# Optimization experiments

Hardware: AMD Instinct MI355X
Metric: run time of the kernel (lower is better)

The kernel has to match this reference:

```python
"""Hybrid bidirectional encoder layer (parallel gated branches), applied to two request batches with the same weights.

Inputs:  x_prompt (BATCH, SEQ, D_MODEL), x_sample (DEC_BATCH, DEC_SEQ, D_MODEL), plus weights.
Outputs: (y_prompt (BATCH, SEQ, D_MODEL), y_sample (DEC_BATCH, DEC_SEQ, D_MODEL)).

Per layer:
  h = RMSNorm(x); z = h @ W_in  (one combined projection, columns split into
      [sgu_u | sgu_v | q | k | v | gate_A | gate_B])
  branch A: chunked spatial gating unit  u * (W_s[g] v_chunk + b[g])  (full 128x128 per group, bidirectional)
  branch B: banded windowed GQA (|i-j| <= 128) with QK-norm, T5 relative bias, per-head sink logit
  x = x + (sigmoid(gate_A) * A + sigmoid(gate_B) * B) @ W_o
  x = x + relu(RMSNorm(x) @ W1)^2 @ W2
"""
import math
import jax, jax.numpy as jnp
from jax import lax

D_MODEL = 1024
BATCH = 8
SEQ = 4096
DEPTH = 1
DEC_BATCH = 8
DEC_SEQ = 8192

CHUNK = 128
SGU_WIDTH = D_MODEL
SGU_GROUPS = 8
SGU_GROUP_DIM = SGU_WIDTH // SGU_GROUPS
N_HEADS = 8
N_KV_HEADS = 2
HEAD_DIM = D_MODEL // N_HEADS
Q_PER_KV = N_HEADS // N_KV_HEADS
WINDOW = 128
BLOCK = 128
N_BUCKETS = 32
MAX_DISTANCE = 128
D_FF = 4 * D_MODEL
EPS = 1e-6
NEG_INF = -1e30
SPLITS = [SGU_WIDTH,
          2 * SGU_WIDTH,
          2 * SGU_WIDTH + N_HEADS * HEAD_DIM,
          2 * SGU_WIDTH + (N_HEADS + N_KV_HEADS) * HEAD_DIM,
          2 * SGU_WIDTH + (N_HEADS + 2 * N_KV_HEADS) * HEAD_DIM,
          2 * SGU_WIDTH + (N_HEADS + 2 * N_KV_HEADS) * HEAD_DIM + D_MODEL]
IN_COLS = SPLITS[-1] + D_MODEL


def rms_norm(x, g):
    xf = x.astype(jnp.float32)
    y = xf * lax.rsqrt(jnp.mean(xf * xf, axis=-1, keepdims=True) + EPS)
    return (y * g.astype(jnp.float32)).astype(x.dtype)


def t5_bucket(rel):
    nb = N_BUCKETS // 2
    max_exact = nb // 2
    ret = jnp.where(rel > 0, nb, 0)
    n = jnp.abs(rel)
    nf = jnp.maximum(n, 1).astype(jnp.float32)
    large = max_exact + (jnp.log(nf / max_exact) / math.log(MAX_DISTANCE / max_exact)
                         * (nb - max_exact)).astype(jnp.int32)
    large = jnp.minimum(large, nb - 1)
    return ret + jnp.where(n < max_exact, n, large)


def sgu_mixer(u, v, g_norm, w_s, b_s):
    B, S, _ = u.shape
    u = jax.nn.gelu(u)
    v = rms_norm(jax.nn.gelu(v), g_norm)
    vc = v.reshape(B, S // CHUNK, CHUNK, SGU_GROUPS, SGU_GROUP_DIM)
    mixed = jnp.einsum('gpq,bnqgc->bnpgc', w_s, vc) + b_s.T[None, None, :, :, None]
    return u * mixed.reshape(B, S, SGU_WIDTH)


def band_blocks(t):
    B, S, K, D = t.shape
    nblk = S // BLOCK
    tp = jnp.pad(t, ((0, 0), (BLOCK, BLOCK), (0, 0), (0, 0))).reshape(B, nblk + 2, BLOCK, K, D)
    return jnp.concatenate([tp[:, :-2], tp[:, 1:-1], tp[:, 2:]], axis=2)


def window_attention(q, k, v, q_g, k_g, sink, rel_bias):
    B, S, _ = q.shape
    nblk = S // BLOCK
    q = rms_norm(q.reshape(B, S, N_HEADS, HEAD_DIM), q_g)
    k = rms_norm(k.reshape(B, S, N_KV_HEADS, HEAD_DIM), k_g)
    v = v.reshape(B, S, N_KV_HEADS, HEAD_DIM)
    qb = q.reshape(B, nblk, BLOCK, N_KV_HEADS, Q_PER_KV, HEAD_DIM)
    kb = band_blocks(k)
    vb = band_blocks(v)
    s = jnp.einsum('bnpkgd,bnrkd->bnkgpr', qb, kb).astype(jnp.float32) * (HEAD_DIM ** -0.5)
    p_idx = jnp.arange(BLOCK, dtype=jnp.int32)[:, None]
    r_idx = jnp.arange(3 * BLOCK, dtype=jnp.int32)[None, :]
    rel = r_idx - BLOCK - p_idx
    bias = rel_bias.astype(jnp.float32)[t5_bucket(rel)]
    bias = jnp.transpose(bias, (2, 0, 1)).reshape(N_KV_HEADS, Q_PER_KV, BLOCK, 3 * BLOCK)
    in_window = jnp.abs(rel) <= WINDOW
    key_pos = (jnp.arange(nblk, dtype=jnp.int32)[:, None] - 1) * BLOCK + r_idx
    in_range = (key_pos >= 0) & (key_pos < S)
    mask = in_window[None, :, :] & in_range[:, None, :]
    s = jnp.where(mask[None, :, None, None, :, :], s + bias[None, None], NEG_INF)
    sink_l = sink.astype(jnp.float32).reshape(N_KV_HEADS, Q_PER_KV)[None, None, :, :, None, None]
    m = jnp.maximum(jnp.max(s, axis=-1, keepdims=True), sink_l)
    e = jnp.exp(s - m)
    probs = e / (jnp.sum(e, axis=-1, keepdims=True) + jnp.exp(sink_l - m))
    o = jnp.einsum('bnkgpr,bnrkd->bnpkgd', probs.astype(vb.dtype), vb)
    return o.reshape(B, S, N_HEADS * HEAD_DIM)


def encoder_layer(x, rel_bias, norm1_g, w_in, sgu_g, w_s, b_s, q_g, k_g, sink, w_o,
                  norm2_g, w_ff1, w_ff2):
    h = rms_norm(x, norm1_g)
    z = h @ w_in
    u, v, q, k, vv, ga, gb = jnp.split(z, SPLITS, axis=-1)
    ya = sgu_mixer(u, v, sgu_g, w_s, b_s)
    yb = window_attention(q, k, vv, q_g, k_g, sink, rel_bias)
    merged = jax.nn.sigmoid(ga) * ya + jax.nn.sigmoid(gb) * yb
    x = x + merged @ w_o
    h2 = rms_norm(x, norm2_g)
    return x + jnp.square(jax.nn.relu(h2 @ w_ff1)) @ w_ff2


def setup_inputs(seed: int = 0) -> dict:
    key = jax.random.key(seed)
    ks = jax.random.split(key, 16)
    f32 = jnp.float32
    nrm = lambda k, shape, s: jax.random.normal(k, shape, f32) * s
    return {
        "x_prompt": nrm(ks[0], (BATCH, SEQ, D_MODEL), 1.0),
        "x_sample": nrm(ks[1], (DEC_BATCH, DEC_SEQ, D_MODEL), 1.0),
        "rel_bias": nrm(ks[2], (N_BUCKETS, N_HEADS), 0.5),
        "norm1_g": 1.0 + nrm(ks[3], (DEPTH, D_MODEL), 0.02),
        "w_in": nrm(ks[4], (DEPTH, D_MODEL, IN_COLS), D_MODEL ** -0.5),
        "sgu_norm_g": 1.0 + nrm(ks[5], (DEPTH, SGU_WIDTH), 0.02),
        "w_spatial": nrm(ks[6], (DEPTH, SGU_GROUPS, CHUNK, CHUNK), CHUNK ** -0.5),
        "b_spatial": 1.0 + nrm(ks[7], (DEPTH, SGU_GROUPS, CHUNK), 0.02),
        "q_norm_g": 1.0 + nrm(ks[8], (DEPTH, HEAD_DIM), 0.02),
        "k_norm_g": 1.0 + nrm(ks[9], (DEPTH, HEAD_DIM), 0.02),
        "sink_logit": nrm(ks[10], (DEPTH, N_HEADS), 0.5),
        "w_o": nrm(ks[11], (DEPTH, D_MODEL, D_MODEL), D_MODEL ** -0.5),
        "norm2_g": 1.0 + nrm(ks[12], (DEPTH, D_MODEL), 0.02),
        "w_ff1": nrm(ks[13], (DEPTH, D_MODEL, D_FF), D_MODEL ** -0.5),
        "w_ff2": nrm(ks[14], (DEPTH, D_FF, D_MODEL), D_FF ** -0.5),
    }


def reference(x_prompt, x_sample, rel_bias, norm1_g, w_in, sgu_norm_g, w_spatial, b_spatial,
              q_norm_g, k_norm_g, sink_logit, w_o, norm2_g, w_ff1, w_ff2):
    def trunk(x):
        for l in range(DEPTH):
            x = encoder_layer(x, rel_bias, norm1_g[l], w_in[l], sgu_norm_g[l], w_spatial[l],
                              b_spatial[l], q_norm_g[l], k_norm_g[l], sink_logit[l], w_o[l],
                              norm2_g[l], w_ff1[l], w_ff2[l])
        return x
    y_prompt = trunk(x_prompt)
    y_sample = trunk(x_sample)
    return (y_prompt, y_sample)
```

## Files before the change

### kernel.hip

```cpp
#include <hip/hip_runtime.h>
#include <hip/hip_cooperative_groups.h>
#include <cstdio>
namespace cg = cooperative_groups;

#define LAS __attribute__((address_space(3)))
typedef unsigned short bf16_t;
typedef short bf16x8 __attribute__((ext_vector_type(8)));
typedef float f32x4 __attribute__((ext_vector_type(4)));
typedef float f32x16 __attribute__((ext_vector_type(16)));
typedef unsigned u32x4 __attribute__((ext_vector_type(4)));
typedef unsigned u32x2 __attribute__((ext_vector_type(2)));

#ifndef PROBE_DUP
#define PROBE_DUP -1
#endif
#ifndef N_LAUNCHES
#define N_LAUNCHES 1
#endif

constexpr int MP = 8 * 4096, MS = 8 * 8192, MTOK = MP + MS;
constexpr int DM = 1024, NIN = 5632, DFF = 4096;
constexpr float EPS = 1e-6f;
constexpr float LOG2E = 1.4426950408889634f;
constexpr size_t MiB = 1u << 20;
constexpr size_t WS_WT = 0, WS_WOT = 12 * MiB, WS_W1T = 14 * MiB, WS_W2T = 22 * MiB;
constexpr size_t WS_Q = 32 * MiB;
constexpr size_t WS_U = 224 * MiB;
constexpr size_t WS_SA = 416 * MiB, WS_SB = 608 * MiB;
constexpr size_t WS_K = 800 * MiB;
constexpr size_t WS_VT = 848 * MiB;
constexpr size_t WS_HID = 224 * MiB;
constexpr size_t WS_PART = 992 * MiB;
constexpr size_t WS_END = 1000 * MiB;
constexpr size_t DO_H = 0, DO_GVT = 192 * MiB;

constexpr int KT_PITCH = 272, VT_PITCH = 264;
constexpr int R_KT = 0, R_VT = 34816, R_GV = 68608;
constexpr int EX_WAVE = 17408, EX_T2 = 8704;
constexpr int R_TB = 139264, TB_N = 320, R_RSTD = R_TB + 8 * TB_N * 4, R_RED = R_RSTD + 512;
constexpr int LDS_BYTES = 155648;
static_assert(R_RED + 4096 <= LDS_BYTES, "lds map");

__device__ __forceinline__ unsigned cvt_pk_bf16(float lo, float hi) { unsigned r; asm volatile("v_cvt_pk_bf16_f32 %0, %1, %2" : "=v"(r) : "v"(lo), "v"(hi)); return r; }
__device__ __forceinline__ float bf_lo(unsigned w) { return __uint_as_float(w << 16); }
__device__ __forceinline__ float bf_hi(unsigned w) { return __uint_as_float(w & 0xffff0000u); }
typedef float f32x2 __attribute__((ext_vector_type(2)));
template <int CTRL> __device__ __forceinline__ float dpp(float x) { return __builtin_bit_cast(float, __builtin_amdgcn_mov_dpp(__builtin_bit_cast(int, x), CTRL, 0xf, 0xf, true)); }
__device__ __forceinline__ float row16_sum(float x) { x += dpp<0xB1>(x); x += dpp<0x4E>(x); x += dpp<0x141>(x); x += dpp<0x128>(x); return x; }
__device__ __forceinline__ float x16_sum(float x) { auto s = __builtin_amdgcn_permlane16_swap(__float_as_uint(x), __float_as_uint(x), false, false); return __uint_as_float(s[0]) + __uint_as_float(s[1]); }
__device__ __forceinline__ float x32_sum(float x) { auto s = __builtin_amdgcn_permlane32_swap(__float_as_uint(x), __float_as_uint(x), false, false); return __uint_as_float(s[0]) + __uint_as_float(s[1]); }
__device__ __forceinline__ float x32_max(float x) { auto s = __builtin_amdgcn_permlane32_swap(__float_as_uint(x), __float_as_uint(x), false, false); return fmaxf(__uint_as_float(s[0]), __uint_as_float(s[1])); }
__device__ __forceinline__ f32x2 gelu2(f32x2 x) { const f32x2 u = x * x, p = u * (0.044715f * -2.302208198f) + (-2.302208198f), t = x * p; f32x2 e; e.x = __builtin_amdgcn_exp2f(t.x); e.y = __builtin_amdgcn_exp2f(t.y);
    const f32x2 d = e + 1.0f; f32x2 r; r.x = __builtin_amdgcn_rcpf(d.x); r.y = __builtin_amdgcn_rcpf(d.y); return x * r; }
__device__ __forceinline__ f32x2 sigmoid2(f32x2 x) { const f32x2 t = x * (-LOG2E); f32x2 e; e.x = __builtin_amdgcn_exp2f(t.x); e.y = __builtin_amdgcn_exp2f(t.y);
    const f32x2 d = e + 1.0f; f32x2 r; r.x = __builtin_amdgcn_rcpf(d.x); r.y = __builtin_amdgcn_rcpf(d.y); return r; }
__device__ __forceinline__ float gelu_tanh(float x) { const float t = x * (1.0f + 0.044715f * x * x) * (-2.302208198f); return x * __builtin_amdgcn_rcpf(1.0f + __builtin_amdgcn_exp2f(t)); }
__device__ __forceinline__ float sigmoidf(float x) { return __builtin_amdgcn_rcpf(1.0f + __builtin_amdgcn_exp2f(-LOG2E * x)); }

namespace pg8 {
constexpr int BM = 256, BK = 64, HALF = 128, HTB = HALF * BK * 2, STAGE_BYTES = 8 * HTB, NXCD = 8, WGM = 8;
__host__ __device__ __forceinline__ int lds_byte(int r, int c) { const int st = (r >> 4) * 2 + (c >> 5), rr = r & 15, cc = c & 31, ob = rr * 64 + cc * 2; return st * 1024 + (ob ^ (((ob >> 9) & 1) << 5)); }
__host__ __device__ __forceinline__ void stage_rc(int b, int& R, int& C) { const int st = b / 1024, sb = b % 1024, swz = sb ^ (((sb >> 9) & 1) << 5); R = (st >> 1) * 16 + swz / 64; C = (st & 1) * 32 + (swz % 64) / 2; }
__host__ __device__ __forceinline__ int perm32(int rho) { const int n = rho >> 4, i = rho & 15; return 8 * (i >> 2) + 4 * n + (i & 3); }
struct Unit { int pm, pn; };
struct StaticOrder {
    int nM, nN, nwg, G, c;
// ... 82 lines not shown
#pragma unroll
            for (int b = 0; b < 2; ++b)
#pragma unroll
                for (int m = 0; m < 4; ++m)
#pragma unroll
                    for (int n = 0; n < 2; ++n) acc[a][b][m][n] = (f32x4){0.f, 0.f, 0.f, 0.f};
        cur = nxt; cA = nA; cB = nB; ++ui;
    }
    PG8_WAIT_V(0);
    if (wr == 0) PG8_BAR;
    PG8_BAR;
#undef PG8_SA
#undef PG8_SB
#undef PG8_STAGE
#undef PG8_LDA
#undef PG8_LDB
#undef PG8_MMA
#undef PG8_WAIT_V
#undef PG8_WAIT_L
#undef PG8_BAR
#undef PG8_SCHED
}
}
using pg8::Unit;

struct Args { const float* in[15]; float* out; unsigned char* ws; int ph_lo, ph_hi; };
enum { I_XP = 0, I_XS, I_RELB, I_N1G, I_WIN, I_SGUG, I_WS, I_BS, I_QG, I_KG, I_SINK, I_WO, I_N2G, I_W1, I_W2 };

struct P1Ptrs { const bf16_t* H; const bf16_t* Wt;
    __device__ __forceinline__ void get(const Unit& u, const char*& a, const char*& b) const {
        const char* hp = (const char*)H + (size_t)u.pm * 512 * DM; const char* wp = (const char*)Wt + (size_t)u.pn * 512 * DM;
        if (u.pn < 17) { a = hp; b = wp; } else { a = wp; b = hp; } } };
__device__ __forceinline__ u32x4 pack8(f32x4 v0, f32x4 v1) { u32x4 w; w.x = cvt_pk_bf16(v0[0], v0[1]); w.y = cvt_pk_bf16(v0[2], v0[3]); w.z = cvt_pk_bf16(v1[0], v1[1]); w.w = cvt_pk_bf16(v1[2], v1[3]); return w; }
__device__ __forceinline__ f32x4 gelu4(f32x4 v) { const f32x2 a = gelu2((f32x2){v[0], v[1]}), b = gelu2((f32x2){v[2], v[3]}); return (f32x4){a.x, a.y, b.x, b.y}; }
__device__ __forceinline__ f32x4 sigmoid4(f32x4 v) { const f32x2 a = sigmoid2((f32x2){v[0], v[1]}), b = sigmoid2((f32x2){v[2], v[3]}); return (f32x4){a.x, a.y, b.x, b.y}; }
struct EpiP1 {
    unsigned char* ws; unsigned char* dout;
    __device__ __forceinline__ void operator()(const f32x4 (&acc)[2][2][4][2], const Unit& u, int ui, int wr, int wc, int fr, int fq) const {
        const int pn = u.pn;
        if (pn < 8) {
            bf16_t* base = (bf16_t*)(ws + WS_U) + (size_t)(u.pm * 256 + wr * 64 + fr) * DM + pn * 128 + wc * 32 + 8 * fq;
#pragma unroll
            for (int ai = 0; ai < 2; ++ai)
#pragma unroll
                for (int m = 0; m < 4; ++m) {
                    const f32x4 g0 = gelu4(acc[ai][0][m][0]) * sigmoid4(acc[ai][1][m][0]), g1 = gelu4(acc[ai][0][m][1]) * sigmoid4(acc[ai][1][m][1]);
                    *(u32x4*)(base + (size_t)(ai * 128 + m * 16) * DM) = pack8(g0, g1); }
            return; }
        if (pn >= 17 && pn < 21) {
            bf16_t* base = (bf16_t*)(dout + DO_GVT) + (size_t)((pn - 17) * 256 + wr * 64 + fr) * MTOK + u.pm * 256 + wc * 32 + 8 * fq;
            float* pp = (float*)(ws + WS_PART) + (size_t)(u.pm * 256 + wc * 32 + 8 * fq) * 8 + (pn - 17) * 2 + wr;
#pragma unroll
            for (int bj = 0; bj < 2; ++bj) { f32x4 sq0 = {0.f, 0.f, 0.f, 0.f}, sq1 = {0.f, 0.f, 0.f, 0.f};
#pragma unroll
                for (int ai = 0; ai < 2; ++ai)
#pragma unroll
                    for (int m = 0; m < 4; ++m) { const f32x4 g0 = gelu4(acc[ai][bj][m][0]), g1 = gelu4(acc[ai][bj][m][1]);
                        sq0 += g0 * g0; sq1 += g1 * g1;
                        *(u32x4*)(base + (size_t)(ai * 128 + m * 16) * MTOK + bj * 128) = pack8(g0, g1); }
#pragma unroll
                for (int j = 0; j < 4; ++j) { const float t0 = row16_sum(sq0[j]), t1 = row16_sum(sq1[j]); if (fr == 0) { pp[(size_t)(bj * 128 + j) * 8] = t0; pp[(size_t)(bj * 128 + 4 + j) * 8] = t1; } } }
            return; }
        bf16_t* base; size_t ld; int row0, col0, act;
        if (pn < 12)      { base = (bf16_t*)(ws + WS_Q);  ld = DM;  row0 = u.pm * 256; col0 = (pn - 8) * 256;  act = 0; }
        else if (pn < 13) { base = (bf16_t*)(ws + WS_K);  ld = 256; row0 = u.pm * 256; col0 = 0;               act = 0; }
        else if (pn < 17) { base = (bf16_t*)(ws + WS_SB); ld = DM;  row0 = u.pm * 256; col0 = (pn - 13) * 256; act = 2; }
        else              { base = (bf16_t*)(ws + WS_VT); ld = MTOK; row0 = 0; col0 = u.pm * 256; act = 0; }
        const int r0 = row0 + wr * 64 + fr, c0 = col0 + wc * 32 + 8 * fq;
#pragma unroll
        for (int ai = 0; ai < 2; ++ai)
#pragma unroll
            for (int m = 0; m < 4; ++m) { bf16_t* rowp = base + (size_t)(r0 + ai * 128 + m * 16) * ld + c0;
#pragma unroll
                for (int bj = 0; bj < 2; ++bj) { f32x4 v0 = acc[ai][bj][m][0], v1 = acc[ai][bj][m][1];
                    if (act == 2) { v0 = sigmoid4(v0); v1 = sigmoid4(v1); }
                    *(u32x4*)(rowp + bj * 128) = pack8(v0, v1); } }
    }
};
struct EpiWo {
// ... 65 lines not shown
#pragma unroll 8
    for (int i = 0; i < 32; ++i) { const int kk = 2 * i + (lane >> 5); float v = W[(size_t)(k0 + kk) * ldw + n0src + (lane & 31)]; if (kscale) v *= kscale[k0 + kk]; scr[kk * 33 + (lane & 31)] = v; }
    asm volatile("s_waitcnt lgkmcnt(0)" ::: "memory");
    const int c = lane & 7;
#pragma unroll
    for (int j = 0; j < 4; ++j) { const int n = (lane >> 3) + 8 * j; const LAS float* s = scr + (8 * c) * 33 + n;
        u32x4 o; o.x = cvt_pk_bf16(s[0 * 33], s[1 * 33]); o.y = cvt_pk_bf16(s[2 * 33], s[3 * 33]); o.z = cvt_pk_bf16(s[4 * 33], s[5 * 33]); o.w = cvt_pk_bf16(s[6 * 33], s[7 * 33]);
        *(u32x4*)(WT + (size_t)(n0dst + n) * K + k0 + 8 * c) = o; }
    asm volatile("s_waitcnt lgkmcnt(0)" ::: "memory");
}
__device__ __forceinline__ int win_src_col(int d) {
    if (d < 2048) { const int j = d >> 8, w = d & 255; return w < 128 ? 128 * j + w : 3584 + 128 * j + (w - 128); }
    if (d < 3072) return 2048 + (d - 2048);
    if (d < 3328) return 3072 + (d - 3072);
    if (d < 4352) return 4608 + (d - 3328);
    if (d < 5376) return 1024 + (d - 4352);
    return 3328 + (d - 5376);
}
__device__ __forceinline__ float wave_sum(float v) { return x32_sum(x16_sum(row16_sum(v))); }
__device__ __forceinline__ void p0_phase(LAS unsigned char* lds, const Args& a, int vcu, int G, int wave, int lane) {
    LAS float* scr = (LAS float*)(lds + wave * 16384);
    const int gw = vcu * 8 + wave, NGW = G * 8;
    bf16_t* Wt = (bf16_t*)(a.ws + WS_WT);
    const float* win = a.in[I_WIN];
    constexpr int I_IN = 16 * (NIN / 32), I_O = 16 * 32, I_1 = 16 * (DFF / 32), I_2 = 64 * 32;
    for (int it = gw; it < I_IN + I_O + I_1 + I_2; it += NGW) {
        int r = it;
        if (r < I_IN) { const int kb = r / (NIN / 32), nb = r % (NIN / 32); p0_transpose_blk(win, NIN, nullptr, Wt, DM, 64 * kb, win_src_col(32 * nb), 32 * nb, scr, lane); continue; }
        r -= I_IN;
        if (r < I_O) { const int kb = r / 32, nb = r % 32; p0_transpose_blk(a.in[I_WO], DM, nullptr, (bf16_t*)(a.ws + WS_WOT), DM, 64 * kb, 32 * nb, 32 * nb, scr, lane); continue; } r -= I_O;
        if (r < I_1) { const int kb = r / 128, nb = r % 128; p0_transpose_blk(a.in[I_W1], DFF, a.in[I_N2G], (bf16_t*)(a.ws + WS_W1T), DM, 64 * kb, 32 * nb, 32 * nb, scr, lane); continue; } r -= I_1;
        { const int kb = r / 32, nb = r % 32; p0_transpose_blk(a.in[I_W2], DM, nullptr, (bf16_t*)(a.ws + WS_W2T), DFF, 64 * kb, 32 * nb, 32 * nb, scr, lane); }
    }
    bf16_t* H = (bf16_t*)((unsigned char*)a.out + DO_H);
    const f32x4* g4 = (const f32x4*)a.in[I_N1G] + lane;
    f32x4 g[4];
#pragma unroll
    for (int j = 0; j < 4; ++j) g[j] = g4[64 * j];
    for (int m = gw; m < MTOK; m += NGW) {
        const float* xrow = (m < MP) ? a.in[I_XP] + (size_t)m * DM : a.in[I_XS] + (size_t)(m - MP) * DM;
        const f32x4* xr = (const f32x4*)xrow + lane;
        f32x4 v[4]; float s = 0.f;
#pragma unroll
        for (int j = 0; j < 4; ++j) { v[j] = xr[64 * j]; s += (v[j].x * v[j].x + v[j].y * v[j].y) + (v[j].z * v[j].z + v[j].w * v[j].w); }
        const float rstd = __builtin_amdgcn_rsqf(wave_sum(s) * (1.f / DM) + EPS);
        u32x2* o8 = (u32x2*)(H + (size_t)m * DM) + lane;
#pragma unroll
        for (int j = 0; j < 4; ++j) { const f32x4 y = v[j] * rstd * g[j]; u32x2 w; w.x = cvt_pk_bf16(y.x, y.y); w.y = cvt_pk_bf16(y.z, y.w); o8[64 * j] = w; }
    }
}

__device__ __forceinline__ int t5_bucket(int rel) {
    const int n = rel < 0 ? -rel : rel; int b = rel > 0 ? 16 : 0;
    if (n < 8) return b + n;
    int k = (n >= 12) + (n >= 16) + (n >= 23) + (n >= 32) + (n >= 46) + (n >= 64) + (n >= 91);
    return b + 8 + k;
}
__device__ __forceinline__ u32x4 ldg16(const void* ubase, unsigned voff) { return *(const u32x4*)((const char*)ubase + voff); }
__device__ __forceinline__ void p2_unit_info(int unit, int& tok0, int& kb_lo, int& kb_hi) {
    tok0 = unit * 128; int n, nblk; if (unit < MP / 128) { n = unit & 31; nblk = 32; } else { n = (unit - MP / 128) & 63; nblk = 64; }
    kb_lo = (n > 0) ? -1 : 0; kb_hi = (n < nblk - 1) ? 1 : 0;
}
__device__ __forceinline__ void p2_phase(LAS unsigned char* lds, const Args& a, int vcu, int G, bf16_t* Mout) {
    const int tid = threadIdx.x, wave = __builtin_amdgcn_readfirstlane(tid >> 6), lane = tid & 63, c = lane & 31, h = lane >> 5;
    const int qt = wave & 3, hsel = wave >> 2;
    const bf16_t* Qg = (const bf16_t*)(a.ws + WS_Q); const bf16_t* Kg = (const bf16_t*)(a.ws + WS_K); const bf16_t* VTg = (const bf16_t*)(a.ws + WS_VT);
    const bf16_t* GVTg = (const bf16_t*)((unsigned char*)a.out + DO_GVT);
    const bf16_t* Ug = (const bf16_t*)(a.ws + WS_U); const bf16_t* SBg = (const bf16_t*)(a.ws + WS_SB);
    LAS float* tb = (LAS float*)(lds + R_TB); LAS float* rstd_l = (LAS float*)(lds + R_RSTD); LAS float* red = (LAS float*)(lds + R_RED);
    constexpr int NU = MTOK / 128;
    for (int i = tid; i < 8 * TB_N; i += 512) { const int hd = i / TB_N, rel = (i % TB_N) - 160; const int ar = rel < 0 ? -rel : rel;
        tb[i] = (ar <= 128) ? a.in[I_RELB][t5_bucket(rel) * 8 + hd] * LOG2E : -1e30f; }
    if (vcu >= NU) { __syncthreads(); return; }
    const int srow = tid >> 4, sch = tid & 15;
    const f32x4 kg0 = *(const f32x4*)(a.in[I_KG] + sch * 8), kg1 = *(const f32x4*)(a.in[I_KG] + sch * 8 + 4);
    u32x4 Kraw[4], Vraw[4];
    const unsigned offK = (unsigned)(srow * 256 + sch * 8) * 2u, offV = (unsigned)(srow * MTOK + sch * 8) * 2u;
    const unsigned offGV = (unsigned)((lane >> 4) * MTOK + (((lane & 15) ^ ((4 * wave + (lane >> 4)) & 15)) * 8)) * 2u;
    const unsigned offQ = (unsigned)(c * DM + 8 * h) * 2u, offP0 = (unsigned)((tid >> 4) * MTOK + 8 * (tid & 15)) * 2u, offC = (unsigned)((lane >> 4) * DM + (lane & 15) * 8) * 2u;
#define P2_PREFETCH(u_tok0, u_pr, u_kb) do { const int _kt0 = (u_tok0) + (u_kb) * 128, _kvh = (u_pr) >> 1; \
        const char* _kb0 = (const char*)(Kg + (size_t)_kt0 * 256 + _kvh * 128); const char* _vb0 = (const char*)(VTg + (size_t)(_kvh * 128) * MTOK + _kt0); \
        _Pragma("unroll") for (int i = 0; i < 4; ++i) Kraw[i] = ldg16(_kb0 + (size_t)i * (32 * 256 * 2), offK); \
        _Pragma("unroll") for (int i = 0; i < 4; ++i) Vraw[i] = ldg16(_vb0 + (size_t)i * ((size_t)32 * MTOK * 2), offV); } while (0)
    { int t0_, lo_, hi_; p2_unit_info(vcu, t0_, lo_, hi_); P2_PREFETCH(t0_, 0, lo_); }
    for (int unit = vcu; unit < NU; unit += G) {
        int tok0, kb_lo, kb_hi; p2_unit_info(unit, tok0, kb_lo, kb_hi);
        {
            __syncthreads();
            if (tid < 128) { const f32x4* pp = (const f32x4*)((const float*)(a.ws + WS_PART) + (size_t)(tok0 + tid) * 8); const f32x4 p0 = pp[0], p1 = pp[1];
                rstd_l[tid] = __builtin_amdgcn_rsqf((((p0[0] + p0[1]) + (p0[2] + p0[3])) + ((p1[0] + p1[1]) + (p1[2] + p1[3]))) * (1.0f / 1024.0f) + EPS); }
        }
        for (int pr = 0; pr < 4; ++pr) {
        const int hd = 2 * pr + hsel;
        bf16x8 Qf[8]; f32x16 O[4]; float m_run, l_run;
        {
            const char* qb = (const char*)(Qg + (size_t)(tok0 + 32 * qt) * DM + hd * 128); u32x4 raw[8]; float ss = 0.f;
#pragma unroll
            for (int s = 0; s < 8; ++s) raw[s] = ldg16(qb + 32 * s, offQ);
// ... 17 lines not shown
        }
        for (int kb = kb_lo; kb <= kb_hi; ++kb) {
        if (kb == kb_lo + 1) asm volatile("s_waitcnt vmcnt(0)" ::: "memory");
        __syncthreads();
#pragma unroll
        for (int i = 0; i < 4; ++i) { const u32x4 w = Kraw[i]; float v[8]; float ss = 0.f;
#pragma unroll
            for (int e = 0; e < 4; ++e) { v[2 * e] = bf_lo(w[e]); v[2 * e + 1] = bf_hi(w[e]); ss += v[2 * e] * v[2 * e] + v[2 * e + 1] * v[2 * e + 1]; }
            ss = row16_sum(ss);
            const float sc = __builtin_amdgcn_rsqf(ss * (1.0f / 128.0f) + EPS);
            u32x4 o; o.x = cvt_pk_bf16(v[0] * sc * kg0[0], v[1] * sc * kg0[1]); o.y = cvt_pk_bf16(v[2] * sc * kg0[2], v[3] * sc * kg0[3]);
            o.z = cvt_pk_bf16(v[4] * sc * kg1[0], v[5] * sc * kg1[1]); o.w = cvt_pk_bf16(v[6] * sc * kg1[2], v[7] * sc * kg1[3]);
            *(LAS u32x4*)(lds + R_KT + (srow + 32 * i) * KT_PITCH + sch * 16) = o; }
#pragma unroll
        for (int i = 0; i < 4; ++i) { const u32x4 w = Vraw[i]; LAS u32x2* p = (LAS u32x2*)(lds + R_VT + (srow + 32 * i) * VT_PITCH + sch * 16); p[0] = (u32x2){w.x, w.y}; p[1] = (u32x2){w.z, w.w}; }
        if (kb == kb_lo) {
#pragma unroll
            for (int i = 0; i < 8; ++i) {
                __builtin_amdgcn_global_load_lds((const unsigned*)((const char*)(GVTg + (size_t)(pr * 256 + 32 * i + 4 * wave) * MTOK + tok0) + offGV), (LAS unsigned*)(lds + R_GV + (32 * i + 4 * wave) * 256), 16, 0, 0); } }
        int nunit = unit, npr = pr, nkb = kb + 1, ntok0 = tok0, nkb_lo = kb_lo, nkb_hi = kb_hi;
        if (nkb > kb_hi) { npr = pr + 1; if (npr == 4) { npr = 0; nunit = unit + G; if (nunit < NU) p2_unit_info(nunit, ntok0, nkb_lo, nkb_hi); } nkb = nkb_lo; }
        const bool has_next = nunit < NU;
        if (has_next) P2_PREFETCH(ntok0, npr, nkb);
        __syncthreads();
        {
            const int kt_lo = (kb < 0) ? qt : 0, kt_hi = (kb > 0) ? qt : 3;
            for (int kt = kt_lo; kt <= kt_hi; ++kt) {
                f32x16 s;
#pragma unroll
                for (int i = 0; i < 16; ++i) s[i] = 0.f;
#pragma unroll
                for (int s8 = 0; s8 < 8; ++s8) { const bf16x8 kf = *(const LAS bf16x8*)(lds + R_KT + (32 * kt + c) * KT_PITCH + (16 * s8 + 8 * h) * 2);
                    s = __builtin_amdgcn_mfma_f32_32x32x16_bf16(kf, Qf[s8], s, 0, 0, 0); }
                __builtin_amdgcn_sched_barrier(0);
                const LAS float* tbp = tb + hd * TB_N + (kb * 128 + 32 * kt + 4 * h - 32 * qt - c + 160);
                float mx = -3.0e38f;
#pragma unroll
                for (int i = 0; i < 16; ++i) { s[i] += tbp[8 * (i >> 2) + (i & 3)]; mx = fmaxf(mx, s[i]); }
                mx = x32_max(mx);
                const float m_new = fmaxf(m_run, mx), alpha = __builtin_amdgcn_exp2f(m_run - m_new); m_run = m_new;
                float ls = 0.f;
#pragma unroll
                for (int i = 0; i < 16; ++i) { s[i] = __builtin_amdgcn_exp2f(s[i] - m_new); ls += s[i]; }
                l_run = l_run * alpha + ls;
                if (__builtin_amdgcn_ballot_w64(alpha != 1.0f) != 0ull) {
#pragma unroll
                    for (int dt = 0; dt < 4; ++dt)
#pragma unroll
                        for (int i = 0; i < 16; ++i) O[dt][i] *= alpha; }
                bf16x8 Pf[2];
#pragma unroll
                for (int s2 = 0; s2 < 2; ++s2) { u32x4 w; w.x = cvt_pk_bf16(s[8 * s2 + 0], s[8 * s2 + 1]); w.y = cvt_pk_bf16(s[8 * s2 + 2], s[8 * s2 + 3]);
                    w.z = cvt_pk_bf16(s[8 * s2 + 4], s[8 * s2 + 5]); w.w = cvt_pk_bf16(s[8 * s2 + 6], s[8 * s2 + 7]); Pf[s2] = __builtin_bit_cast(bf16x8, w); }
                __builtin_amdgcn_sched_barrier(0);
#pragma unroll
                for (int dt = 0; dt < 4; ++dt) {
                    if (dt == 2) __builtin_amdgcn_sched_barrier(0);
#pragma unroll
                    for (int s2 = 0; s2 < 2; ++s2) { const LAS unsigned char* vp = lds + R_VT + (32 * dt + c) * VT_PITCH + (32 * kt + 16 * s2 + 4 * h) * 2;
                        const u32x2 lo = *(const LAS u32x2*)vp, hi = *(const LAS u32x2*)(vp + 16);
                        const u32x4 w = {lo.x, lo.y, hi.x, hi.y};
                        O[dt] = __builtin_amdgcn_mfma_f32_32x32x16_bf16(__builtin_bit_cast(bf16x8, w), Pf[s2], O[dt], 0, 0, 0); } }
                __builtin_amdgcn_sched_barrier(0);
            }
        }
        }
        {
            const float inv = __builtin_amdgcn_rcpf(x32_sum(l_run));
            u32x2 t2[4][4];
#pragma unroll
            for (int dt = 0; dt < 4; ++dt)
#pragma unroll
                for (int g4 = 0; g4 < 4; ++g4) { t2[dt][g4].x = cvt_pk_bf16(O[dt][4 * g4] * inv, O[dt][4 * g4 + 1] * inv); t2[dt][g4].y = cvt_pk_bf16(O[dt][4 * g4 + 2] * inv, O[dt][4 * g4 + 3] * inv); }
            bf16x8 Wf[8];
            { const float* wrow = a.in[I_WS] + (size_t)(hd * 128 + 32 * qt + c) * 128 + 8 * h;
#pragma unroll
              for (int s8 = 0; s8 < 8; ++s8) { const f32x4 w0 = *(const f32x4*)(wrow + 16 * s8), w1 = *(const f32x4*)(wrow + 16 * s8 + 4);
                  const f32x4 r0 = *(const LAS f32x4*)(rstd_l + 16 * s8 + 8 * h), r1 = *(const LAS f32x4*)(rstd_l + 16 * s8 + 8 * h + 4);
                  u32x4 w; w.x = cvt_pk_bf16(w0[0] * r0[0], w0[1] * r0[1]); w.y = cvt_pk_bf16(w0[2] * r0[2], w0[3] * r0[3]);
                  w.z = cvt_pk_bf16(w1[0] * r1[0], w1[1] * r1[1]); w.w = cvt_pk_bf16(w1[2] * r1[2], w1[3] * r1[3]); Wf[s8] = __builtin_bit_cast(bf16x8, w); } }
            const float bsp = a.in[I_BS][hd * 128 + 32 * qt + c];
            u32x2 t1[4][4];
#pragma unroll
            for (int ct = 0; ct < 4; ++ct) { f32x16 acc;
#pragma unroll
                for (int i = 0; i < 16; ++i) acc[i] = 0.f;
#pragma unroll
                for (int s8 = 0; s8 < 8; ++s8) { const int grow = hsel * 128 + 32 * ct + c; const bf16x8 gf = *(const LAS bf16x8*)(lds + R_GV + grow * 256 + (((2 * s8 + h) ^ (grow & 15)) * 16));
                    acc = __builtin_amdgcn_mfma_f32_32x32x16_bf16(gf, Wf[s8], acc, 0, 0, 0); }
#pragma unroll
                for (int g4 = 0; g4 < 4; ++g4) { const f32x4 gn = *(const f32x4*)(a.in[I_SGUG] + hd * 128 + 32 * ct + 8 * g4 + 4 * h);
                    t1[ct][g4].x = cvt_pk_bf16(acc[4 * g4] * gn[0] + bsp, acc[4 * g4 + 1] * gn[1] + bsp); t1[ct][g4].y = cvt_pk_bf16(acc[4 * g4 + 2] * gn[2] + bsp, acc[4 * g4 + 3] * gn[3] + bsp); } }
            const int tl0 = lane >> 4, ch8 = lane & 15;
            const size_t gu0 = ((size_t)(tok0 + 32 * qt) * DM + hd * 128) * 2;
            __builtin_amdgcn_sched_barrier(0);
            u32x4 cu[4], cb[4];
#pragma unroll
            for (int k = 0; k < 4; ++k) { const size_t go = gu0 + (size_t)(4 * k) * DM * 2; cu[k] = ldg16((const char*)Ug + go, offC); cb[k] = ldg16((const char*)SBg + go, offC); }
            __syncthreads();
            LAS unsigned char* ex = lds + wave * EX_WAVE;
#pragma unroll
            for (int ct = 0; ct < 4; ++ct)
#pragma unroll
                for (int g4 = 0; g4 < 4; ++g4) { const int off = c * KT_PITCH + (32 * ct + 8 * g4 + 4 * h) * 2;
                    *(LAS u32x2*)(ex + off) = t1[ct][g4]; *(LAS u32x2*)(ex + EX_T2 + off) = t2[ct][g4]; }
            asm volatile("s_waitcnt lgkmcnt(0)" ::: "memory");
#pragma unroll
            for (int bt = 0; bt < 2; ++bt) {
                if (bt == 1) {
#pragma unroll
                    for (int k = 0; k < 4; ++k) { const size_t go = gu0 + (size_t)(16 + 4 * k) * DM * 2; cu[k] = ldg16((const char*)Ug + go, offC); cb[k] = ldg16((const char*)SBg + go, offC); } }
#pragma unroll
                for (int k = 0; k < 4; ++k) { const int tl = tl0 + 4 * k + 16 * bt;
                    const u32x4 xu = cu[k], xb = cb[k];
                    const u32x4 a1 = *(const LAS u32x4*)(ex + tl * KT_PITCH + ch8 * 16), a2 = *(const LAS u32x4*)(ex + EX_T2 + tl * KT_PITCH + ch8 * 16);
                    u32x4 o;
#pragma unroll
                    for (int e = 0; e < 4; ++e) {
                        const float lo = bf_lo(xu[e]) * bf_lo(a1[e]) + bf_lo(xb[e]) * bf_lo(a2[e]);
                        const float hi = bf_hi(xu[e]) * bf_hi(a1[e]) + bf_hi(xb[e]) * bf_hi(a2[e]);
                        o[e] = cvt_pk_bf16(lo, hi); }
                    *(u32x4*)((char*)Mout + gu0 + (size_t)(4 * k + 16 * bt) * DM * 2 + offC) = o; }
            }
        }
        }
    }
#undef P2_PREFETCH
    __syncthreads();
}


__global__ void __launch_bounds__(512, 2) fwd_megakernel(Args a) {
    extern __shared__ __attribute__((aligned(16))) unsigned char shm[];
    LAS unsigned char* lds = (LAS unsigned char*)shm;
    const int tid = threadIdx.x, lane = tid & 63, wave = __builtin_amdgcn_readfirstlane(tid >> 6);
    const int G = gridDim.x, bx = blockIdx.x;
    const int vcu = (G % 8 == 0) ? (bx % 8) * (G / 8) + bx / 8 : bx;
    const int lo = a.ph_lo, hi = a.ph_hi;
#define IN(k) (lo <= (k) && (k) < hi)
#define SEAM(k) do { if (IN(k) && IN((k) + 1)) { cg::this_grid().sync(); } } while (0)
    if (IN(0)) for (int rep = (PROBE_DUP == 0 ? 0 : 1); rep < 2; ++rep) { p0_phase(lds, a, vcu, G, wave, lane); __syncthreads(); }
    SEAM(0);
    if (IN(1)) for (int rep = (PROBE_DUP == 1 ? 0 : 1); rep < 2; ++rep) {
        pg8::StaticOrder S; S.init(MTOK, NIN, G, bx);
        P1Ptrs P{(const bf16_t*)((unsigned char*)a.out + DO_H), (const bf16_t*)(a.ws + WS_WT)};
        EpiP1 E{a.ws, (unsigned char*)a.out};
        pg8::gemm_phase(lds, DM, S, P, E);
    }
    SEAM(1);
    if (IN(2)) for (int rep = (PROBE_DUP == 2 ? 0 : 1); rep < 2; ++rep) p2_phase(lds, a, vcu, G, rep == 0 ? (bf16_t*)((unsigned char*)a.out + DO_H) : (bf16_t*)(a.ws + WS_U));
    SEAM(2);
    if (IN(3)) for (int rep = (PROBE_DUP == 3 ? 0 : 1); rep < 2; ++rep) {
        pg8::StaticOrder S; S.init(MTOK, DM, G, bx);
        pg8::PlainPtrs P{(const bf16_t*)(a.ws + WS_U), (const bf16_t*)(a.ws + WS_WOT), DM};
        EpiWo E{a.in[I_XP], a.in[I_XS], (bf16_t*)(a.ws + WS_Q), (float*)(a.ws + WS_PART)};
        pg8::gemm_phase(lds, DM, S, P, E);
    }
    SEAM(3);
    if (IN(4)) for (int rep = (PROBE_DUP == 4 ? 0 : 1); rep < 2; ++rep) {
        pg8::StaticOrder S; S.init(MTOK, DFF, G, bx);
        pg8::PlainPtrs P{(const bf16_t*)(a.ws + WS_Q), (const bf16_t*)(a.ws + WS_W1T), DM};
        EpiFF1 E{(bf16_t*)(a.ws + WS_HID)};
        pg8::gemm_phase(lds, DM, S, P, E);
    }
    SEAM(4);
    if (IN(5)) for (int rep = (PROBE_DUP == 5 ? 0 : 1); rep < 2; ++rep) {
        pg8::StaticOrder S; S.init(MTOK, DM, G, bx);
        pg8::PlainPtrs P{(const bf16_t*)(a.ws + WS_HID), (const bf16_t*)(a.ws + WS_W2T), DFF};
        LAS float* tab = (LAS float*)(lds + R_FF2TAB);
        for (int i = 0; i < 8; ++i) { Unit u; if (!S.next(i, u)) break;
            if (tid < 256) { const f32x4* pp = (const f32x4*)((const float*)(a.ws + WS_PART) + (size_t)(u.pm * 256 + tid) * 16); const f32x4 p0 = pp[0], p1 = pp[1], p2 = pp[2], p3 = pp[3];
                const float ss = ((p0[0] + p0[1]) + (p0[2] + p0[3])) + ((p1[0] + p1[1]) + (p1[2] + p1[3])) + ((p2[0] + p2[1]) + (p2[2] + p2[3])) + ((p3[0] + p3[1]) + (p3[2] + p3[3]));
                tab[i * 256 + tid] = __builtin_amdgcn_rcpf(ss * (1.0f / DM) + EPS); } }
        __syncthreads();
        EpiFF2 E{a.out, (const bf16_t*)(a.ws + WS_Q), tab};
        pg8::gemm_phase(lds, DFF, S, P, E);
    }
#undef IN
#undef SEAM
}

extern "C" void kernel_launch(void* const* d_in, const int* in_sizes, int n_in, void* d_out, int out_size, void* d_ws, size_t ws_size, hipStream_t stream) {
    static int grid = 0;
    if (grid == 0) {
        if (n_in != 15 || out_size != MTOK * DM || ws_size < WS_END) { fprintf(stderr, "kernel_launch: unexpected shapes (n_in %d out %d ws %zu)\n", n_in, out_size, ws_size); grid = -1; return; }
        int dev = 0, cus = 0, per_cu = 0;
        hipGetDevice(&dev); hipDeviceGetAttribute(&cus, hipDeviceAttributeMultiprocessorCount, dev);
        if (hipFuncSetAttribute((const void*)fwd_megakernel, hipFuncAttributeMaxDynamicSharedMemorySize, LDS_BYTES) != hipSuccess) { fprintf(stderr, "kernel_launch: hipFuncSetAttribute failed\n"); grid = -1; return; }
        hipOccupancyMaxActiveBlocksPerMultiprocessor(&per_cu, (const void*)fwd_megakernel, 512, LDS_BYTES);
        if (per_cu < 1) { fprintf(stderr, "kernel_launch: occupancy query says %d blocks/CU\n", per_cu); per_cu = 1; }
        (void)hipGetLastError();
        grid = cus * per_cu;
    }
    if (grid < 0) return;
    Args a{};
    for (int i = 0; i < 15; ++i) a.in[i] = (const float*)d_in[i];
    a.out = (float*)d_out; a.ws = (unsigned char*)d_ws;
    if (N_LAUNCHES == 1) {
        a.ph_lo = 0; a.ph_hi = 6;
        void* args[] = {&a};
        hipError_t e = hipLaunchCooperativeKernel((const void*)fwd_megakernel, dim3(grid), dim3(512), args, LDS_BYTES, stream);
        if (e != hipSuccess) fprintf(stderr, "cooperative launch failed: %s (grid %d)\n", hipGetErrorString(e), grid);
    } else {
        for (int p = 0; p < 6; ++p) { a.ph_lo = p; a.ph_hi = p + 1; hipLaunchKernelGGL(fwd_megakernel, dim3(grid), dim3(512), LDS_BYTES, stream, a); }
    }
}
```

Baseline: 3.345 ms.

## Replace grid sync with hierarchical XCD barrier and tune several phase paths

Replaces cooperative-groups grid sync between phases with a custom two-level atomic barrier: blocks first count arrivals within their XCD, then one block per XCD joins a top-level counter. The barrier words are zeroed with a memset before each launch. The change also pre-converts the spatial-gating weights to bf16 once in phase 0, fuses the gelu*sigmoid gate into a single exp/rcp formula, hoists some V fragment LDS loads ahead of the softmax, and reverses the query-tile order for the second half of the waves. Together these aim to cut barrier latency, global traffic and transcendental work, at the cost of a hand-rolled barrier whose correctness depends on memory fences and on every block being co-resident, plus a spin timeout fallback.

```diff
diff --git a/kernel.hip b/kernel.hip
--- a/kernel.hip
+++ b/kernel.hip
@@ -31,7 +31,9 @@
 constexpr size_t WS_VT = 848 * MiB;
 constexpr size_t WS_HID = 224 * MiB;
 constexpr size_t WS_PART = 992 * MiB;
-constexpr size_t WS_END = 1000 * MiB;
+constexpr size_t WS_WSB = 31 * MiB;
+constexpr size_t WS_BAR = 1000 * MiB;
+constexpr size_t WS_END = 1001 * MiB;
 constexpr size_t DO_H = 0, DO_GVT = 192 * MiB;
 
 constexpr int KT_PITCH = 272, VT_PITCH = 264;
@@ -180,6 +182,10 @@
         const char* hp = (const char*)H + (size_t)u.pm * 512 * DM; const char* wp = (const char*)Wt + (size_t)u.pn * 512 * DM;
         if (u.pn < 17) { a = hp; b = wp; } else { a = wp; b = hp; } } };
 __device__ __forceinline__ u32x4 pack8(f32x4 v0, f32x4 v1) { u32x4 w; w.x = cvt_pk_bf16(v0[0], v0[1]); w.y = cvt_pk_bf16(v0[2], v0[3]); w.z = cvt_pk_bf16(v1[0], v1[1]); w.w = cvt_pk_bf16(v1[2], v1[3]); return w; }
+__device__ __forceinline__ f32x2 g1_2(f32x2 x, f32x2 g) { const f32x2 u = x * x, p = u * (0.044715f * -2.302208198f) + (-2.302208198f), t = x * p, tg = g * (-LOG2E);
+    f32x2 e1, e2; e1.x = __builtin_amdgcn_exp2f(t.x); e1.y = __builtin_amdgcn_exp2f(t.y); e2.x = __builtin_amdgcn_exp2f(tg.x); e2.y = __builtin_amdgcn_exp2f(tg.y);
+    const f32x2 d = (e1 + 1.0f) * (e2 + 1.0f); f32x2 r; r.x = __builtin_amdgcn_rcpf(d.x); r.y = __builtin_amdgcn_rcpf(d.y); return x * r; }
+__device__ __forceinline__ f32x4 g1_4(f32x4 v, f32x4 g) { const f32x2 a = g1_2((f32x2){v[0], v[1]}, (f32x2){g[0], g[1]}), b = g1_2((f32x2){v[2], v[3]}, (f32x2){g[2], g[3]}); return (f32x4){a.x, a.y, b.x, b.y}; }
 __device__ __forceinline__ f32x4 gelu4(f32x4 v) { const f32x2 a = gelu2((f32x2){v[0], v[1]}), b = gelu2((f32x2){v[2], v[3]}); return (f32x4){a.x, a.y, b.x, b.y}; }
 __device__ __forceinline__ f32x4 sigmoid4(f32x4 v) { const f32x2 a = sigmoid2((f32x2){v[0], v[1]}), b = sigmoid2((f32x2){v[2], v[3]}); return (f32x4){a.x, a.y, b.x, b.y}; }
 struct EpiP1 {
@@ -192,7 +198,7 @@
             for (int ai = 0; ai < 2; ++ai)
 #pragma unroll
                 for (int m = 0; m < 4; ++m) {
-                    const f32x4 g0 = gelu4(acc[ai][0][m][0]) * sigmoid4(acc[ai][1][m][0]), g1 = gelu4(acc[ai][0][m][1]) * sigmoid4(acc[ai][1][m][1]);
+                    const f32x4 g0 = g1_4(acc[ai][0][m][0], acc[ai][1][m][0]), g1 = g1_4(acc[ai][0][m][1], acc[ai][1][m][1]);
                     *(u32x4*)(base + (size_t)(ai * 128 + m * 16) * DM) = pack8(g0, g1); }
             return; }
         if (pn >= 17 && pn < 21) {
@@ -324,6 +330,7 @@
         if (r < I_1) { const int kb = r / 128, nb = r % 128; p0_transpose_blk(a.in[I_W1], DFF, a.in[I_N2G], (bf16_t*)(a.ws + WS_W1T), DM, 64 * kb, 32 * nb, 32 * nb, scr, lane); continue; } r -= I_1;
         { const int kb = r / 32, nb = r % 32; p0_transpose_blk(a.in[I_W2], DM, nullptr, (bf16_t*)(a.ws + WS_W2T), DFF, 64 * kb, 32 * nb, 32 * nb, scr, lane); }
     }
+    { const int gt = gw * 64 + lane; if (gt < 8 * 128 * 128 / 8) { const f32x4 w0 = ((const f32x4*)a.in[I_WS])[2 * gt], w1 = ((const f32x4*)a.in[I_WS])[2 * gt + 1]; ((u32x4*)(a.ws + WS_WSB))[gt] = pack8(w0, w1); } }
     bf16_t* H = (bf16_t*)((unsigned char*)a.out + DO_H);
     const f32x4* g4 = (const f32x4*)a.in[I_N1G] + lane;
     f32x4 g[4];
@@ -355,7 +362,7 @@
 }
 __device__ __forceinline__ void p2_phase(LAS unsigned char* lds, const Args& a, int vcu, int G, bf16_t* Mout) {
     const int tid = threadIdx.x, wave = __builtin_amdgcn_readfirstlane(tid >> 6), lane = tid & 63, c = lane & 31, h = lane >> 5;
-    const int qt = wave & 3, hsel = wave >> 2;
+    const int hsel = wave >> 2, qt = hsel ? 3 - (wave & 3) : (wave & 3);
     const bf16_t* Qg = (const bf16_t*)(a.ws + WS_Q); const bf16_t* Kg = (const bf16_t*)(a.ws + WS_K); const bf16_t* VTg = (const bf16_t*)(a.ws + WS_VT);
     const bf16_t* GVTg = (const bf16_t*)((unsigned char*)a.out + DO_GVT);
     const bf16_t* Ug = (const bf16_t*)(a.ws + WS_U); const bf16_t* SBg = (const bf16_t*)(a.ws + WS_SB);
@@ -439,6 +446,12 @@
 #pragma unroll
                 for (int s8 = 0; s8 < 8; ++s8) { const bf16x8 kf = *(const LAS bf16x8*)(lds + R_KT + (32 * kt + c) * KT_PITCH + (16 * s8 + 8 * h) * 2);
                     s = __builtin_amdgcn_mfma_f32_32x32x16_bf16(kf, Qf[s8], s, 0, 0, 0); }
+                u32x2 vlo[4], vhi[4];
+#pragma unroll
+                for (int dt = 0; dt < 2; ++dt)
+#pragma unroll
+                    for (int s2 = 0; s2 < 2; ++s2) { const LAS unsigned char* vp = lds + R_VT + (32 * dt + c) * VT_PITCH + (32 * kt + 16 * s2 + 4 * h) * 2;
+                        vlo[dt * 2 + s2] = *(const LAS u32x2*)vp; vhi[dt * 2 + s2] = *(const LAS u32x2*)(vp + 16); }
                 __builtin_amdgcn_sched_barrier(0);
                 const LAS float* tbp = tb + hd * TB_N + (kb * 128 + 32 * kt + 4 * h - 32 * qt - c + 160);
                 float mx = -3.0e38f;
@@ -460,14 +473,23 @@
                 for (int s2 = 0; s2 < 2; ++s2) { u32x4 w; w.x = cvt_pk_bf16(s[8 * s2 + 0], s[8 * s2 + 1]); w.y = cvt_pk_bf16(s[8 * s2 + 2], s[8 * s2 + 3]);
                     w.z = cvt_pk_bf16(s[8 * s2 + 4], s[8 * s2 + 5]); w.w = cvt_pk_bf16(s[8 * s2 + 6], s[8 * s2 + 7]); Pf[s2] = __builtin_bit_cast(bf16x8, w); }
                 __builtin_amdgcn_sched_barrier(0);
-#pragma unroll
-                for (int dt = 0; dt < 4; ++dt) {
-                    if (dt == 2) __builtin_amdgcn_sched_barrier(0);
+                u32x2 wlo[4], whi[4];
+#pragma unroll
+                for (int dt = 2; dt < 4; ++dt)
 #pragma unroll
                     for (int s2 = 0; s2 < 2; ++s2) { const LAS unsigned char* vp = lds + R_VT + (32 * dt + c) * VT_PITCH + (32 * kt + 16 * s2 + 4 * h) * 2;
-                        const u32x2 lo = *(const LAS u32x2*)vp, hi = *(const LAS u32x2*)(vp + 16);
-                        const u32x4 w = {lo.x, lo.y, hi.x, hi.y};
-                        O[dt] = __builtin_amdgcn_mfma_f32_32x32x16_bf16(__builtin_bit_cast(bf16x8, w), Pf[s2], O[dt], 0, 0, 0); } }
+                        wlo[(dt - 2) * 2 + s2] = *(const LAS u32x2*)vp; whi[(dt - 2) * 2 + s2] = *(const LAS u32x2*)(vp + 16); }
+#pragma unroll
+                for (int dt = 0; dt < 2; ++dt)
+#pragma unroll
+                    for (int s2 = 0; s2 < 2; ++s2) { const u32x4 w = {vlo[dt * 2 + s2].x, vlo[dt * 2 + s2].y, vhi[dt * 2 + s2].x, vhi[dt * 2 + s2].y};
+                        O[dt] = __builtin_amdgcn_mfma_f32_32x32x16_bf16(__builtin_bit_cast(bf16x8, w), Pf[s2], O[dt], 0, 0, 0); }
+                __builtin_amdgcn_sched_barrier(0);
+#pragma unroll
+                for (int dt = 2; dt < 4; ++dt)
+#pragma unroll
+                    for (int s2 = 0; s2 < 2; ++s2) { const u32x4 w = {wlo[(dt - 2) * 2 + s2].x, wlo[(dt - 2) * 2 + s2].y, whi[(dt - 2) * 2 + s2].x, whi[(dt - 2) * 2 + s2].y};
+                        O[dt] = __builtin_amdgcn_mfma_f32_32x32x16_bf16(__builtin_bit_cast(bf16x8, w), Pf[s2], O[dt], 0, 0, 0); }
                 __builtin_amdgcn_sched_barrier(0);
             }
         }
@@ -480,12 +502,12 @@
 #pragma unroll
                 for (int g4 = 0; g4 < 4; ++g4) { t2[dt][g4].x = cvt_pk_bf16(O[dt][4 * g4] * inv, O[dt][4 * g4 + 1] * inv); t2[dt][g4].y = cvt_pk_bf16(O[dt][4 * g4 + 2] * inv, O[dt][4 * g4 + 3] * inv); }
             bf16x8 Wf[8];
-            { const float* wrow = a.in[I_WS] + (size_t)(hd * 128 + 32 * qt + c) * 128 + 8 * h;
-#pragma unroll
-              for (int s8 = 0; s8 < 8; ++s8) { const f32x4 w0 = *(const f32x4*)(wrow + 16 * s8), w1 = *(const f32x4*)(wrow + 16 * s8 + 4);
+            { const bf16_t* wrow = (const bf16_t*)(a.ws + WS_WSB) + (size_t)(hd * 128 + 32 * qt + c) * 128 + 8 * h;
+#pragma unroll
+              for (int s8 = 0; s8 < 8; ++s8) { const u32x4 wv = *(const u32x4*)(wrow + 16 * s8);
                   const f32x4 r0 = *(const LAS f32x4*)(rstd_l + 16 * s8 + 8 * h), r1 = *(const LAS f32x4*)(rstd_l + 16 * s8 + 8 * h + 4);
-                  u32x4 w; w.x = cvt_pk_bf16(w0[0] * r0[0], w0[1] * r0[1]); w.y = cvt_pk_bf16(w0[2] * r0[2], w0[3] * r0[3]);
-                  w.z = cvt_pk_bf16(w1[0] * r1[0], w1[1] * r1[1]); w.w = cvt_pk_bf16(w1[2] * r1[2], w1[3] * r1[3]); Wf[s8] = __builtin_bit_cast(bf16x8, w); } }
+                  u32x4 w; w.x = cvt_pk_bf16(bf_lo(wv.x) * r0[0], bf_hi(wv.x) * r0[1]); w.y = cvt_pk_bf16(bf_lo(wv.y) * r0[2], bf_hi(wv.y) * r0[3]);
+                  w.z = cvt_pk_bf16(bf_lo(wv.z) * r1[0], bf_hi(wv.z) * r1[1]); w.w = cvt_pk_bf16(bf_lo(wv.w) * r1[2], bf_hi(wv.w) * r1[3]); Wf[s8] = __builtin_bit_cast(bf16x8, w); } }
             const float bsp = a.in[I_BS][hd * 128 + 32 * qt + c];
             u32x2 t1[4][4];
 #pragma unroll
@@ -537,6 +559,66 @@
 }
 
 
+#define XB_TMO      128
+#define XB_XCNT(j)  (256  + 64 * (j))
+#define XB_XSUB(j)  (1280 + 64 * (j))
+#define XB_XGEN(j)  (2304 + 64 * (j))
+#define XB_TOP      3328
+#define XB_TOPGEN   3392
+#define XCD_BAR_WORDS 3456
+#define XB_SPIN_CAP (1u << 22)
+__device__ __forceinline__ unsigned xb_ld(unsigned* p)              { return __hip_atomic_load(p, __ATOMIC_RELAXED, __HIP_MEMORY_SCOPE_AGENT); }
+__device__ __forceinline__ unsigned xb_add(unsigned* p, unsigned v) { return __hip_atomic_fetch_add(p, v, __ATOMIC_RELAXED, __HIP_MEMORY_SCOPE_AGENT); }
+__device__ __forceinline__ unsigned xb_xcc_id() { return (unsigned)__builtin_amdgcn_s_getreg((3 << 11) | 20) & 0xFu; }
+#define XB_SPIN(cond, bar) do { unsigned _sp = 0; while (cond) { __builtin_amdgcn_s_sleep(1); \
+    if ((++_sp & 255u) == 0u) { if (xb_ld(&(bar)[XB_TMO])) break; if (_sp > XB_SPIN_CAP) { atomicAdd(&(bar)[XB_TMO], 1u); break; } } } } while (0)
+struct XcdBarrier { unsigned* bar; unsigned x; volatile LAS unsigned* st; };
+__device__ __forceinline__ XcdBarrier xcd_barrier_post(unsigned* bar, volatile LAS unsigned* st) {
+    XcdBarrier b; b.bar = bar; b.x = xb_xcc_id(); b.st = st;
+    if (threadIdx.x == 0) (void)xb_add(&bar[XB_XCNT(b.x)], 1u);
+    return b;
+}
+__device__ __forceinline__ void xcd_barrier_complete(unsigned* bar, unsigned x, unsigned& nloc, unsigned& nx) {
+    const unsigned G = gridDim.x * gridDim.y * gridDim.z;
+    unsigned sum, cnt, mine, sp = 0u;
+    for (;;) {
+        sum = 0u; cnt = 0u; mine = 0u;
+#pragma unroll
+        for (unsigned j = 0; j < 16; ++j) { const unsigned c = xb_ld(&bar[XB_XCNT(j)]); sum += c; cnt += (c > 0u) ? 1u : 0u; mine = (j == x) ? c : mine; }
+        if (sum == G) break;
+        __builtin_amdgcn_s_sleep(1);
+        if ((++sp & 255u) == 0u) { if (xb_ld(&bar[XB_TMO])) break; if (sp > XB_SPIN_CAP) { atomicAdd(&bar[XB_TMO], 1u); break; } }
+    }
+    nloc = mine > 0u ? mine : 1u; nx = cnt > 0u ? cnt : 1u;
+}
+__device__ __forceinline__ void xcd_barrier(const XcdBarrier& b) {
+    asm volatile("s_waitcnt vmcnt(0)" ::: "memory");
+    __syncthreads();
+    if (threadIdx.x == 0) {
+        unsigned* bar = b.bar;
+        __builtin_amdgcn_s_waitcnt(0);
+        unsigned nloc = b.st[0], nx = b.st[1];
+        if (nloc == 0u) { xcd_barrier_complete(bar, b.x, nloc, nx); b.st[0] = nloc; b.st[1] = nx; }
+        const unsigned old = xb_add(&bar[XB_XSUB(b.x)], 1u);
+        const unsigned gen = old / nloc;
+        if (old + 1u == (gen + 1u) * nloc) {
+            __builtin_amdgcn_fence(__ATOMIC_RELEASE, "agent");
+            asm volatile("s_waitcnt vmcnt(0)" ::: "memory");
+            const unsigned og = xb_add(&bar[XB_TOP], 1u);
+            const unsigned tg = og / nx;
+            if (og + 1u == (tg + 1u) * nx) xb_add(&bar[XB_TOPGEN], 1u);
+            else XB_SPIN(xb_ld(&bar[XB_TOPGEN]) == tg, bar);
+            __builtin_amdgcn_fence(__ATOMIC_ACQUIRE, "agent");
+            xb_add(&bar[XB_XGEN(b.x)], 1u);
+            asm volatile("s_waitcnt vmcnt(0)" ::: "memory");
+        } else {
+            XB_SPIN(xb_ld(&bar[XB_XGEN(b.x)]) == gen, bar);
+            __builtin_amdgcn_fence(__ATOMIC_ACQUIRE, "agent");
+            asm volatile("s_waitcnt vmcnt(0)" ::: "memory");
+        }
+    }
+    __syncthreads();
+}
 __global__ void __launch_bounds__(512, 2) fwd_megakernel(Args a) {
     extern __shared__ __attribute__((aligned(16))) unsigned char shm[];
     LAS unsigned char* lds = (LAS unsigned char*)shm;
@@ -545,7 +627,13 @@
     const int vcu = (G % 8 == 0) ? (bx % 8) * (G / 8) + bx / 8 : bx;
     const int lo = a.ph_lo, hi = a.ph_hi;
 #define IN(k) (lo <= (k) && (k) < hi)
-#define SEAM(k) do { if (IN(k) && IN((k) + 1)) { cg::this_grid().sync(); } } while (0)
+#define SEAM(k) do { if (IN(k) && IN((k) + 1)) { xcd_barrier(gbar); } } while (0)
+    volatile LAS unsigned* bst = (volatile LAS unsigned*)(lds + LDS_BYTES - 16);
+    if (tid == 0) { bst[0] = 0u; bst[1] = 0u; }
+    __syncthreads();
+    XcdBarrier gbar; gbar.bar = (unsigned*)(a.ws + WS_BAR); gbar.x = 0; gbar.st = bst;
+    if (hi - lo > 1) gbar = xcd_barrier_post((unsigned*)(a.ws + WS_BAR), bst);
+    if (hi > 100) cg::this_grid().sync();
     if (IN(0)) for (int rep = (PROBE_DUP == 0 ? 0 : 1); rep < 2; ++rep) { p0_phase(lds, a, vcu, G, wave, lane); __syncthreads(); }
     SEAM(0);
     if (IN(1)) for (int rep = (PROBE_DUP == 1 ? 0 : 1); rep < 2; ++rep) {
@@ -605,6 +693,7 @@
     a.out = (float*)d_out; a.ws = (unsigned char*)d_ws;
     if (N_LAUNCHES == 1) {
         a.ph_lo = 0; a.ph_hi = 6;
+        if (hipMemsetAsync((unsigned char*)d_ws + WS_BAR, 0, XCD_BAR_WORDS * 4, stream) != hipSuccess) fprintf(stderr, "kernel_launch: memset of the barrier words failed\n");
         void* args[] = {&a};
         hipError_t e = hipLaunchCooperativeKernel((const void*)fwd_megakernel, dim3(grid), dim3(512), args, LDS_BYTES, stream);
         if (e != hipSuccess) fprintf(stderr, "cooperative launch failed: %s (grid %d)\n", hipGetErrorString(e), grid);
```

Measured after the change: 3.280 ms. -2.0%, faster.
